# Performance work log

Hardware: AMD Instinct MI355X
Metric: run time of the kernel (lower is better)

## Reference

```python
"""Hybrid autoregressive decoder trunk: DEPTH layers with parallel head groups (Hymba-style).

Each layer: RMSNorm -> ONE combined input projection whose columns are partitioned into
  (a) MoBA block-sparse causal attention group (6 heads x 64, NoPE),
  (b) Mamba-2 SSD group (6 heads x 64, 2 B/C groups, state 128, causal depthwise conv on x/B/C,
      chunked scan, SiLU gate + gated RMSNorm),
  (c) multi-scale causal pooling group (4 channel groups x 64, trailing windows 2/4/8/16),
-> concatenation over head groups -> ONE output projection -> residual add,
then RMSNorm -> dense SwiGLU FFN -> residual add. A final RMSNorm closes the trunk.

Inputs: x (BATCH, SEQ, D_MODEL) float32 plus per-layer parameters stacked on a leading DEPTH axis.
Output: (BATCH, SEQ, D_MODEL).
"""
import math
import jax, jax.numpy as jnp
from jax import lax

D_MODEL = 1024
BATCH = 8
SEQ = 2048
DEPTH = 4

ATTN_HEADS = 6
ATTN_HEAD_DIM = 64
ATTN_WIDTH = ATTN_HEADS * ATTN_HEAD_DIM
MOBA_BLOCK = 256
MOBA_TOPK = 3
MOBA_QUERY_CHUNK = 64
SSD_HEADS = 6
SSD_HEAD_DIM = 64
SSD_WIDTH = SSD_HEADS * SSD_HEAD_DIM
SSD_GROUPS = 2
SSD_STATE = 128
SSD_CONV = 4
SSD_CHUNK = 128
XBC_WIDTH = SSD_WIDTH + 2 * SSD_GROUPS * SSD_STATE
POOL_WINDOWS = (2, 4, 8, 16)
POOL_GROUPS = len(POOL_WINDOWS)
POOL_GROUP_DIM = 64
POOL_WIDTH = POOL_GROUPS * POOL_GROUP_DIM
MIX_WIDTH = ATTN_WIDTH + SSD_WIDTH + POOL_WIDTH
IN_PROJ_WIDTH = 3 * ATTN_WIDTH + SSD_WIDTH + XBC_WIDTH + SSD_HEADS + POOL_WIDTH
FFN_HIDDEN = ((8 * D_MODEL // 3 + 255) // 256) * 256
NORM_EPS = 1e-6
NEG_INF = -1e30


def rmsnorm(x, g):
    xf = x.astype(jnp.float32)
    xf = xf * lax.rsqrt(jnp.mean(xf * xf, axis=-1, keepdims=True) + NORM_EPS)
    return xf.astype(x.dtype) * g


def causal_depthwise_conv(x, w, b):
    k_width, ch = w.shape
    y = lax.conv_general_dilated(
        x, w[:, None, :], window_strides=(1,), padding=[(k_width - 1, 0)],
        dimension_numbers=('NWC', 'WIO', 'NWC'), feature_group_count=ch)
    return y + b


def moba_attention(q, k, v):
    bsz, n_heads, seq, hd = q.shape
    n_blocks = -(-seq // MOBA_BLOCK)
    pad = n_blocks * MOBA_BLOCK - seq
    k_p = jnp.pad(k, ((0, 0), (0, 0), (0, pad), (0, 0)))
    v_p = jnp.pad(v, ((0, 0), (0, 0), (0, pad), (0, 0)))
    k_blocks = k_p.reshape(bsz, n_heads, n_blocks, MOBA_BLOCK, hd)
    v_blocks = v_p.reshape(bsz, n_heads, n_blocks, MOBA_BLOCK, hd)
    k_mean = jnp.mean(k_blocks, axis=3)
    n_sel = min(MOBA_TOPK, n_blocks)
    scale = hd ** -0.5
    b_idx = jnp.arange(bsz)[:, None, None, None]
    h_idx = jnp.arange(n_heads)[None, :, None, None]
    block_ids = jnp.arange(n_blocks)

    def query_chunk(c):
        q0 = c * MOBA_QUERY_CHUNK
        qc = lax.dynamic_slice_in_dim(q, q0, MOBA_QUERY_CHUNK, axis=2)
        blk = q0 // MOBA_BLOCK
        gate = jnp.einsum('bhqd,bhnd->bhqn', qc, k_mean).astype(jnp.float32)
        gate = jnp.where(block_ids < blk, gate, NEG_INF)
        _, idx = lax.top_k(gate, n_sel)
        valid = jnp.arange(n_sel) < blk
        k_sel = k_blocks[b_idx, h_idx, idx]
        v_sel = v_blocks[b_idx, h_idx, idx]
        s_sel = jnp.einsum('bhqd,bhqnkd->bhqnk', qc, k_sel).astype(jnp.float32) * scale
        s_sel = jnp.where(valid[:, None], s_sel, NEG_INF)
        s_sel = s_sel.reshape(bsz, n_heads, MOBA_QUERY_CHUNK, n_sel * MOBA_BLOCK)
        k_own = lax.dynamic_index_in_dim(k_blocks, blk, axis=2, keepdims=False)
        v_own = lax.dynamic_index_in_dim(v_blocks, blk, axis=2, keepdims=False)
        s_own = jnp.einsum('bhqd,bhkd->bhqk', qc, k_own).astype(jnp.float32) * scale
        q_pos = q0 + jnp.arange(MOBA_QUERY_CHUNK)
        k_pos = blk * MOBA_BLOCK + jnp.arange(MOBA_BLOCK)
        s_own = jnp.where(k_pos[None, :] <= q_pos[:, None], s_own, NEG_INF)
        p = jax.nn.softmax(jnp.concatenate([s_sel, s_own], axis=-1), axis=-1).astype(v.dtype)
        p_sel = p[..., :n_sel * MOBA_BLOCK].reshape(bsz, n_heads, MOBA_QUERY_CHUNK, n_sel, MOBA_BLOCK)
        p_own = p[..., n_sel * MOBA_BLOCK:]
        return (jnp.einsum('bhqnk,bhqnkd->bhqd', p_sel, v_sel)
                + jnp.einsum('bhqk,bhkd->bhqd', p_own, v_own))

    out = lax.map(query_chunk, jnp.arange(seq // MOBA_QUERY_CHUNK))
    return out.transpose(1, 0, 3, 2, 4).reshape(bsz, seq, n_heads * hd)


def ssd_mixer(xbc, z, dt_raw, conv_w, conv_b, dt_bias, a_log, d_skip, norm_w):
    bsz, seq, _ = xbc.shape
    n_chunks = seq // SSD_CHUNK
    rep = SSD_HEADS // SSD_GROUPS
    xbc = jax.nn.silu(causal_depthwise_conv(xbc, conv_w, conv_b)).astype(jnp.float32)
    xs, b_in, c_in = jnp.split(xbc, [SSD_WIDTH, SSD_WIDTH + SSD_GROUPS * SSD_STATE], axis=-1)
    x_h = xs.reshape(bsz, seq, SSD_HEADS, SSD_HEAD_DIM)
    b_h = jnp.repeat(b_in.reshape(bsz, seq, SSD_GROUPS, SSD_STATE), rep, axis=2)
    c_h = jnp.repeat(c_in.reshape(bsz, seq, SSD_GROUPS, SSD_STATE), rep, axis=2)
    dt = jax.nn.softplus(dt_raw.astype(jnp.float32) + dt_bias.astype(jnp.float32))
    a = -jnp.exp(a_log.astype(jnp.float32))

    def chunks(t):
        return t.reshape((bsz, n_chunks, SSD_CHUNK) + t.shape[2:])

    xdt = chunks(x_h * dt[..., None])
    b_c, c_c = chunks(b_h), chunks(c_h)
    a_cum = jnp.cumsum(chunks(dt * a).transpose(0, 3, 1, 2), axis=-1)
    causal = jnp.tril(jnp.ones((SSD_CHUNK, SSD_CHUNK), dtype=bool))
    decay = jnp.exp(jnp.where(causal, a_cum[..., :, None] - a_cum[..., None, :], -jnp.inf))
    y_diag = jnp.einsum('bclhn,bcshn,bhcls,bcshp->bclhp', c_c, b_c, decay, xdt)
    decay_to_end = jnp.exp(a_cum[..., -1:] - a_cum)
    states = jnp.einsum('bclhn,bhcl,bclhp->bchpn', b_c, decay_to_end, xdt)
    chunk_decay = jnp.exp(a_cum[..., -1])

    def step(h, inp):
        st, d = inp
        return h * d[..., None, None] + st, h

    _, prev = lax.scan(step, jnp.zeros_like(states[:, 0]),
                       (states.transpose(1, 0, 2, 3, 4), chunk_decay.transpose(2, 0, 1)))
    prev = prev.transpose(1, 0, 2, 3, 4)
    y_off = jnp.einsum('bclhn,bchpn,bhcl->bclhp', c_c, prev, jnp.exp(a_cum))
    y = (y_diag + y_off).reshape(bsz, seq, SSD_HEADS, SSD_HEAD_DIM) + x_h * d_skip.astype(jnp.float32)[:, None]
    y = y.reshape(bsz, seq, SSD_WIDTH) * jax.nn.silu(z.astype(jnp.float32))
    yg = y.reshape(bsz, seq, SSD_GROUPS, SSD_WIDTH // SSD_GROUPS)
    yg = yg * lax.rsqrt(jnp.mean(yg * yg, axis=-1, keepdims=True) + NORM_EPS)
    return (yg.reshape(bsz, seq, SSD_WIDTH) * norm_w.astype(jnp.float32)).astype(z.dtype)


def pool_mixer(p, pool_w, pool_scale):
    bsz, seq, _ = p.shape
    pg = p.astype(jnp.float32).reshape(bsz, seq, POOL_GROUPS, POOL_GROUP_DIM)
    csum = jnp.concatenate([jnp.zeros_like(pg[:, :1]), jnp.cumsum(pg, axis=1)], axis=1)
    t = jnp.arange(seq)[:, None]
    win = jnp.asarray(POOL_WINDOWS, dtype=jnp.int32)[None, :]
    start = jnp.maximum(t + 1 - win, 0)
    lower = csum[:, start, jnp.arange(POOL_GROUPS)[None, :], :]
    count = jnp.minimum(t + 1, win).astype(jnp.float32)
    mean = (csum[:, 1:] - lower) / count[None, :, :, None]
    mixed = jnp.einsum('bsgc,gcd->bsgd', mean - pg, pool_w.astype(jnp.float32))
    return (mixed.reshape(bsz, seq, POOL_WIDTH) * pool_scale.astype(jnp.float32)).astype(p.dtype)


def hybrid_layer(x, norm_mix, w_in, conv_w, conv_b, dt_bias, a_log, d_skip, ssd_norm,
                 pool_w, pool_scale, w_out, norm_ffn, w_gate_up, w_down):
    bsz, seq, _ = x.shape
    h = rmsnorm(x, norm_mix)
    u = h @ w_in
    sizes = (ATTN_WIDTH, ATTN_WIDTH, ATTN_WIDTH, SSD_WIDTH, XBC_WIDTH, SSD_HEADS, POOL_WIDTH)
    offsets = []
    acc = 0
    for s in sizes[:-1]:
        acc += s
        offsets.append(acc)
    q, k, v, z, xbc, dt_raw, p_in = jnp.split(u, offsets, axis=-1)

    def heads(t):
        return t.reshape(bsz, seq, ATTN_HEADS, ATTN_HEAD_DIM).transpose(0, 2, 1, 3)

    y_attn = moba_attention(heads(q), heads(k), heads(v))
    y_ssd = ssd_mixer(xbc, z, dt_raw, conv_w, conv_b, dt_bias, a_log, d_skip, ssd_norm)
    y_pool = pool_mixer(p_in, pool_w, pool_scale)
    x = x + jnp.concatenate([y_attn, y_ssd, y_pool], axis=-1) @ w_out
    h = rmsnorm(x, norm_ffn)
    gate, up = jnp.split(h @ w_gate_up, 2, axis=-1)
    return x + (jax.nn.silu(gate) * up) @ w_down


def setup_inputs(seed: int = 0) -> dict:
    key = jax.random.key(seed)
    ks = jax.random.split(key, 16)
    nrm = jax.random.normal
    dt0 = jnp.exp(jax.random.uniform(ks[5], (DEPTH, SSD_HEADS), minval=math.log(1e-3), maxval=math.log(1e-1)))
    return {
        'x': nrm(ks[0], (BATCH, SEQ, D_MODEL), jnp.float32),
        'norm_mix': 1.0 + 0.05 * nrm(ks[1], (DEPTH, D_MODEL), jnp.float32),
        'w_in': nrm(ks[2], (DEPTH, D_MODEL, IN_PROJ_WIDTH), jnp.float32) * D_MODEL ** -0.5,
        'conv_w': nrm(ks[3], (DEPTH, SSD_CONV, XBC_WIDTH), jnp.float32) * SSD_CONV ** -0.5,
        'conv_b': 0.02 * nrm(ks[4], (DEPTH, XBC_WIDTH), jnp.float32),
        'dt_bias': dt0 + jnp.log(-jnp.expm1(-dt0)),
        'a_log': jnp.log(jax.random.uniform(ks[6], (DEPTH, SSD_HEADS), minval=1.0, maxval=16.0)),
        'd_skip': 1.0 + 0.1 * nrm(ks[7], (DEPTH, SSD_HEADS), jnp.float32),
        'ssd_norm': 1.0 + 0.05 * nrm(ks[8], (DEPTH, SSD_WIDTH), jnp.float32),
        'pool_w': nrm(ks[9], (DEPTH, POOL_GROUPS, POOL_GROUP_DIM, POOL_GROUP_DIM), jnp.float32) * POOL_GROUP_DIM ** -0.5,
        'pool_scale': 1.0 + 0.1 * nrm(ks[10], (DEPTH, POOL_WIDTH), jnp.float32),
        'w_out': nrm(ks[11], (DEPTH, MIX_WIDTH, D_MODEL), jnp.float32) * MIX_WIDTH ** -0.5,
        'norm_ffn': 1.0 + 0.05 * nrm(ks[12], (DEPTH, D_MODEL), jnp.float32),
        'w_gate_up': nrm(ks[13], (DEPTH, D_MODEL, 2 * FFN_HIDDEN), jnp.float32) * D_MODEL ** -0.5,
        'w_down': nrm(ks[14], (DEPTH, FFN_HIDDEN, D_MODEL), jnp.float32) * FFN_HIDDEN ** -0.5,
        'norm_final': 1.0 + 0.05 * nrm(ks[15], (D_MODEL,), jnp.float32),
    }


def reference(x, norm_mix, w_in, conv_w, conv_b, dt_bias, a_log, d_skip, ssd_norm,
              pool_w, pool_scale, w_out, norm_ffn, w_gate_up, w_down, norm_final):
    for l in range(DEPTH):
        x = hybrid_layer(x, norm_mix[l], w_in[l], conv_w[l], conv_b[l], dt_bias[l], a_log[l],
                         d_skip[l], ssd_norm[l], pool_w[l], pool_scale[l], w_out[l],
                         norm_ffn[l], w_gate_up[l], w_down[l])
    return rmsnorm(x, norm_final)
```

## Files before the change

### kernel.hip

```cpp
#include <hip/hip_runtime.h>
#include <hip/hip_cooperative_groups.h>
#include <cstdio>
#include <cstdint>
namespace cg = cooperative_groups;
namespace pg8 {
#define PG8_LAS __attribute__((address_space(3)))
typedef unsigned short bf16_t;
typedef short bf16x8 __attribute__((ext_vector_type(8)));
typedef float f32x4 __attribute__((ext_vector_type(4)));
typedef unsigned u32x4 __attribute__((ext_vector_type(4)));
constexpr int BM = 256, BK = 64, HALF = 128, HTB = HALF * BK * 2  , STAGE_BYTES = 8 * HTB, NXCD = 8, WGM = 8;

__host__ __device__ __forceinline__ int lds_byte(int r, int c) { const int st = (r >> 4) * 2 + (c >> 5), rr = r & 15, cc = c & 31, ob = rr * 64 + cc * 2; return st * 1024 + (ob ^ (((ob >> 9) & 1) << 5)); }
__host__ __device__ __forceinline__ void stage_rc(int b, int& R, int& C) { const int st = b / 1024, sb = b % 1024, swz = sb ^ (((sb >> 9) & 1) << 5); R = (st >> 1) * 16 + swz / 64; C = (st & 1) * 32 + (swz % 64) / 2; }
__host__ __device__ __forceinline__ int perm32(int rho) { const int n = rho >> 4, i = rho & 15; return 8 * (i >> 2) + 4 * n + (i & 3); }

struct Unit { int pm, pn; };
struct Gemm { const bf16_t* A; const bf16_t* Bt; int M, N, K; };

struct StaticOrder {
    int nM, nN, nwg, G, c;
    __host__ __device__ void init(int M, int N, int G_, int c_) { nM = M / BM; nN = N / BM; nwg = nM * nN; G = G_; c = c_; }
    __host__ __device__ bool next(int i, Unit& u) const {
        const long L = (long)i * G + c; if (L >= nwg) return false;
// ... 174 lines not shown

#define LAS __attribute__((address_space(3)))
typedef unsigned short bf16;
typedef unsigned v4u __attribute__((ext_vector_type(4)));
typedef unsigned v2u __attribute__((ext_vector_type(2)));
typedef float f32x4 __attribute__((ext_vector_type(4)));
constexpr int BATCH = 8, SEQ = 2048, T = BATCH * SEQ, D = 1024, DEPTH = 4;
constexpr int INW = 2694, NIN = 2816, FF = 2816, NGU = 5632;
constexpr int UQ = 0, UK = 384, UV = 768, UZ = 1152, UXS = 1536, UP = 2432;
constexpr int XBC = 896;
constexpr float EPS = 1e-6f;
constexpr size_t MiB = 1u << 20;
constexpr size_t WS_CTL = 0;
constexpr size_t WS_WIN = 1 * MiB, WS_WOUT = 23 * MiB, WS_WGU = 31 * MiB, WS_WD = 75 * MiB;
constexpr size_t WS_DTW = 97 * MiB, WS_PWT = WS_DTW + 128 * 1024, WS_KM = WS_DTW + 256 * 1024, WS_CD = WS_DTW + 512 * 1024;
constexpr size_t WS_DT = 98 * MiB, WS_H = 99 * MiB, WS_U = 131 * MiB, WS_ST = 219 * MiB, WS_END = 243 * MiB;
constexpr int LDS_BYTES = 147456;
#ifndef NAIVE_ATTN
#define NAIVE_ATTN 0
#endif
#ifndef NAIVE_SSD
#define NAIVE_SSD 0
#endif
#ifndef NAIVE_POOL
#define NAIVE_POOL 0
#endif
#ifndef DUP_S
#define DUP_S 0
#endif
#ifndef SYNC_REP
#define SYNC_REP 1
#endif
constexpr int NPH = 9;
constexpr int N_PHASES = 2 + DEPTH * NPH;

__device__ __forceinline__ float bf2f(unsigned short u) { return __builtin_bit_cast(float, (unsigned)u << 16); }
__device__ __forceinline__ unsigned f2bf(float f) { unsigned u = __builtin_bit_cast(unsigned, f); return (u + 0x7fffu + ((u >> 16) & 1u)) >> 16; }
__device__ __forceinline__ unsigned pk2(float lo, float hi) { return f2bf(lo) | (f2bf(hi) << 16); }
#define SWZ_XOR(v, m) __builtin_bit_cast(float, __builtin_amdgcn_ds_swizzle(__builtin_bit_cast(int, (v)), ((m) << 10) | 0x1f))
__device__ __forceinline__ float half_sum(float v) { v += SWZ_XOR(v, 1); v += SWZ_XOR(v, 2); v += SWZ_XOR(v, 4); v += SWZ_XOR(v, 8); v += SWZ_XOR(v, 16); return v; }
__device__ __forceinline__ float wave_sum(float v) {
    v = half_sum(v);
    return __builtin_bit_cast(float, __builtin_amdgcn_readlane(__builtin_bit_cast(int, v), 0)) + __builtin_bit_cast(float, __builtin_amdgcn_readlane(__builtin_bit_cast(int, v), 32));
}
__device__ __forceinline__ float wave_max(float v) {
    v = fmaxf(v, SWZ_XOR(v, 1)); v = fmaxf(v, SWZ_XOR(v, 2)); v = fmaxf(v, SWZ_XOR(v, 4)); v = fmaxf(v, SWZ_XOR(v, 8)); v = fmaxf(v, SWZ_XOR(v, 16));
// ... 195 lines not shown
        diff[idx] = s / (float)cnt - bf2f(U[(size_t)row * NIN + UP + c]); }
    __syncthreads();
    for (int idx = tid; idx < 8 * 256; idx += 512) { const int tt = idx >> 8, dc = idx & 255, g = dc >> 6, dd = dc & 63;
        const float* w = P.in[I_POOLW] + ((size_t)(l * 4 + g) * 64) * 64 + dd; float acc = 0.f;
        for (int c = 0; c < 64; ++c) acc += diff[tt * 256 + g * 64 + c] * w[c * 64];
        MIX[(size_t)(tok0 + tt) * D + 768 + dc] = (bf16)f2bf(acc * P.in[I_POOLS][l * 256 + dc]); }
}
typedef float f32x16 __attribute__((ext_vector_type(16)));
typedef short s16x8 __attribute__((ext_vector_type(8)));
typedef short s16x4 __attribute__((ext_vector_type(4)));
typedef short v4i16_t __attribute__((ext_vector_type(4)));
#define MFMA32(a, b, c) __builtin_amdgcn_mfma_f32_32x32x16_bf16((a), (b), (c), 0, 0, 0)
__device__ __forceinline__ s16x4 lds_tr(LAS const unsigned char* p) { return __builtin_bit_cast(s16x4, __builtin_amdgcn_ds_read_tr16_b64_v4i16((LAS v4i16_t*)p)); }
__device__ __forceinline__ float xhalf_sum(float v) { float a = v, b = v; asm volatile("s_nop 1\n\tv_permlane32_swap_b32 %0, %1" : "+v"(a), "+v"(b)); return a + b; }
__device__ __forceinline__ float xhalf_max(float v) { float a = v, b = v; asm volatile("s_nop 1\n\tv_permlane32_swap_b32 %0, %1" : "+v"(a), "+v"(b)); return fmaxf(a, b); }
constexpr int AT_KS = 144;
constexpr int AT_TILE = 64 * AT_KS;
constexpr int AT_K0 = 0, AT_V0 = 2 * AT_TILE, AT_KM = 4 * AT_TILE, AT_PART = AT_KM + 8 * 64 * 4;
__device__ __forceinline__ void attn_unit(const Params& P, int b, int h, int blk, LAS unsigned char* lds, int tid, int wid, int lane) {
    const bf16* U = (const bf16*)(P.ws + WS_U); bf16* MIX = (bf16*)(P.ws + WS_H);
    const int r = lane & 31, hh = lane >> 5;
    const size_t row0 = (size_t)b * SEQ;
    LAS float* KM = (LAS float*)(lds + AT_KM);
    __syncthreads();
    if (blk >= 4) {
        LAS float* part = (LAS float*)(lds + AT_PART);
        const int d2 = tid & 31, kg = tid >> 5;
        for (int j = 0; j < blk; ++j) {
            const unsigned* kp = (const unsigned*)(U + (row0 + j * 256 + kg * 16) * NIN + UK + h * 64) + d2;
            float s0 = 0.f, s1 = 0.f;
#pragma unroll
            for (int i = 0; i < 16; ++i) { const unsigned w = kp[(size_t)i * (NIN / 2)]; s0 += bf2f(w & 0xffff); s1 += bf2f(w >> 16); }
            part[(j * 16 + kg) * 64 + 2 * d2] = s0; part[(j * 16 + kg) * 64 + 2 * d2 + 1] = s1;
        }
        __syncthreads();
        if (tid < blk * 64) { const int j = tid >> 6, d = tid & 63; float s = 0.f;
#pragma unroll
            for (int k = 0; k < 16; ++k) s += part[(j * 16 + k) * 64 + d];
            KM[j * 64 + d] = s * (1.f / 256.f); }
        __syncthreads();
    }
    const int qrow = blk * 256 + wid * 32 + r;
    s16x8 qf[4];
    { const v4u* qp = (const v4u*)(U + (row0 + qrow) * NIN + UQ + h * 64 + 8 * hh);
#pragma unroll
      for (int s = 0; s < 4; ++s) qf[s] = __builtin_bit_cast(s16x8, qp[2 * s]); }
    unsigned sel = (1u << blk) - 1u;
    if (blk >= 4) {
        float gate[8];
#pragma unroll
        for (int j = 0; j < 8; ++j) gate[j] = -3e38f;
#pragma unroll
        for (int j = 0; j < 7; ++j) if (j < blk) { float g = 0.f;
#pragma unroll
            for (int s = 0; s < 4; ++s) {
                const f32x4 k0 = *(LAS const f32x4*)(KM + j * 64 + 16 * s + 8 * hh), k1 = *(LAS const f32x4*)(KM + j * 64 + 16 * s + 8 * hh + 4);
                g += bf2f((unsigned short)qf[s][0]) * k0.x + bf2f((unsigned short)qf[s][1]) * k0.y + bf2f((unsigned short)qf[s][2]) * k0.z + bf2f((unsigned short)qf[s][3]) * k0.w
                   + bf2f((unsigned short)qf[s][4]) * k1.x + bf2f((unsigned short)qf[s][5]) * k1.y + bf2f((unsigned short)qf[s][6]) * k1.z + bf2f((unsigned short)qf[s][7]) * k1.w; }
            gate[j] = xhalf_sum(g); }
        sel = 0u;
#pragma unroll
        for (int t = 0; t < 3; ++t) { int best = 0; float bv = -3.4e38f;
#pragma unroll
            for (int j = 0; j < 8; ++j) { const bool ok = !((sel >> j) & 1u) && gate[j] > bv; bv = ok ? gate[j] : bv; best = ok ? j : best; }
            sel |= 1u << best; }
    }
    const int ntiles = 4 + 4 * blk;
    const int ldrow = tid >> 3, ldch = tid & 7;
    const bf16* kvbase = U + (row0 + ldrow) * NIN + UK + h * 64 + ldch * 8;
    const int ldoff = ldrow * AT_KS + ldch * 16;
    auto tile_key0 = [&](int i) { return i < 4 ? blk * 256 + i * 64 : (i - 4) * 64; };
    v4u kreg, vreg;
    { const bf16* p0 = kvbase + (size_t)tile_key0(0) * NIN; kreg = *(const v4u*)p0; vreg = *(const v4u*)(p0 + 384); }
    *(LAS v4u*)(lds + AT_K0 + ldoff) = kreg; *(LAS v4u*)(lds + AT_V0 + ldoff) = vreg;
    __syncthreads();
    f32x16 o0, o1;
#pragma unroll
    for (int i = 0; i < 16; ++i) { o0[i] = 0.f; o1[i] = 0.f; }
    float m = -1e30f, lsum = 0.f;
    const float SC = 0.125f * 1.44269504088896f;
    const int i16 = lane & 15, b16 = (lane >> 4) & 1;
    const int troff = (i16 >> 2) * AT_KS + (16 * b16) * 2 + 8 * (i16 & 3);
    for (int i = 0; i < ntiles; ++i) {
        const int buf = i & 1;
        if (i + 1 < ntiles) { const bf16* p1 = kvbase + (size_t)tile_key0(i + 1) * NIN; kreg = *(const v4u*)p1; vreg = *(const v4u*)(p1 + 384); }
        bool need; int jpast = -1, kt = i;
        if (i < 4) need = (64 * i <= 32 * wid + 31);
        else { jpast = (i - 4) >> 2; need = __builtin_amdgcn_ballot_w64((sel >> jpast) & 1u) != 0ull; }
        if (need) {
            LAS const unsigned char* Kt = lds + AT_K0 + buf * AT_TILE; LAS const unsigned char* Vt = lds + AT_V0 + buf * AT_TILE;
            f32x16 sA, sB;
#pragma unroll
            for (int e = 0; e < 16; ++e) { sA[e] = 0.f; sB[e] = 0.f; }
#pragma unroll
            for (int s = 0; s < 4; ++s) {
                const s16x8 ka = *(LAS const s16x8*)(Kt + r * AT_KS + 32 * s + 16 * hh);
                const s16x8 kb = *(LAS const s16x8*)(Kt + (32 + r) * AT_KS + 32 * s + 16 * hh);
                sA = MFMA32(ka, qf[s], sA); sB = MFMA32(kb, qf[s], sB);
            }
            const bool lane_on = (i < 4) || ((sel >> jpast) & 1u);
            const int qpos = 32 * wid + r;
            float mx = -1e30f;
#pragma unroll
            for (int e = 0; e < 16; ++e) {
                const int kr = (e & 3) + 8 * (e >> 2) + 4 * hh;
                float a = sA[e] * SC, c = sB[e] * SC;
                if (i < 4) { if (64 * kt + kr > qpos) a = -1e30f; if (64 * kt + 32 + kr > qpos) c = -1e30f; }
                if (!lane_on) { a = -1e30f; c = -1e30f; }
                sA[e] = a; sB[e] = c; mx = fmaxf(mx, fmaxf(a, c));
            }
            mx = xhalf_max(mx);
            const float mn = fmaxf(m, mx), alpha = __builtin_amdgcn_exp2f(m - mn);
            m = mn;
            float ps = 0.f;
#pragma unroll
            for (int e = 0; e < 16; ++e) { sA[e] = __builtin_amdgcn_exp2f(sA[e] - mn); sB[e] = __builtin_amdgcn_exp2f(sB[e] - mn); ps += sA[e] + sB[e]; }
            lsum = lsum * alpha + ps;
#pragma unroll
            for (int e = 0; e < 16; ++e) { o0[e] *= alpha; o1[e] *= alpha; }
#pragma unroll
            for (int sub = 0; sub < 2; ++sub)
#pragma unroll
                for (int s2 = 0; s2 < 2; ++s2) {
                    s16x8 pb;
#pragma unroll
                    for (int jj = 0; jj < 8; jj += 2) { const float x0 = sub ? sB[8 * s2 + jj] : sA[8 * s2 + jj], x1 = sub ? sB[8 * s2 + jj + 1] : sA[8 * s2 + jj + 1];
                        const unsigned w = pk2(x0, x1); pb[jj] = (short)(w & 0xffff); pb[jj + 1] = (short)(w >> 16); }
                    const int klo = 32 * sub + 16 * s2 + 4 * hh;
#pragma unroll
                    for (int db = 0; db < 2; ++db) {
                        const s16x4 lo = lds_tr(Vt + klo * AT_KS + troff + 64 * db), hi = lds_tr(Vt + (klo + 8) * AT_KS + troff + 64 * db);
                        const s16x8 va = __builtin_shufflevector(lo, hi, 0, 1, 2, 3, 4, 5, 6, 7);
                        if (db == 0) o0 = MFMA32(va, pb, o0); else o1 = MFMA32(va, pb, o1);
                    }
                }
        }
        if (i + 1 < ntiles) { *(LAS v4u*)(lds + AT_K0 + (buf ^ 1) * AT_TILE + ldoff) = kreg; *(LAS v4u*)(lds + AT_V0 + (buf ^ 1) * AT_TILE + ldoff) = vreg; }
        __syncthreads();
    }
    const float inv = 1.f / xhalf_sum(lsum);
    bf16* orow = MIX + (row0 + qrow) * D + h * 64 + 4 * hh;
#pragma unroll
    for (int g = 0; g < 4; ++g) {
        v2u w0, w1;
        w0.x = pk2(o0[4 * g] * inv, o0[4 * g + 1] * inv); w0.y = pk2(o0[4 * g + 2] * inv, o0[4 * g + 3] * inv);
        w1.x = pk2(o1[4 * g] * inv, o1[4 * g + 1] * inv); w1.y = pk2(o1[4 * g + 2] * inv, o1[4 * g + 3] * inv);
        *(v2u*)(orow + 8 * g) = w0; *(v2u*)(orow + 32 + 8 * g) = w1;
    }
}
constexpr int SX_S = 400, SB_S = 272;
constexpr int S_X = 0, S_B = 51200, S_C = 86016, S_PREV = 120832, S_DT = 138240, S_AC = S_DT + 1536, S_DA = S_AC + 1536;
__device__ __forceinline__ int crow16(int i, int hh) { return (i & 3) + 8 * (i >> 2) + 4 * hh; }
template <bool PHASE_A>
__device__ __forceinline__ void ssd_stage(const Params& P, int l, int b, int c, int g, LAS unsigned char* lds, int tid) {
// ... 13 lines not shown
        float w[4][8], bias[8], xw[3][8];
#pragma unroll
        for (int k = 0; k < 4; ++k) { const f32x4 a = *(const f32x4*)(cw + k * XBC), d = *(const f32x4*)(cw + k * XBC + 4);
            w[k][0] = a.x; w[k][1] = a.y; w[k][2] = a.z; w[k][3] = a.w; w[k][4] = d.x; w[k][5] = d.y; w[k][6] = d.z; w[k][7] = d.w; }
        { const f32x4 a = *(const f32x4*)cb, d = *(const f32x4*)(cb + 4); bias[0] = a.x; bias[1] = a.y; bias[2] = a.z; bias[3] = a.w; bias[4] = d.x; bias[5] = d.y; bias[6] = d.z; bias[7] = d.w; }
        const bf16* src = U + (row0 + tg * 16) * NIN + UXS + ch;
        const bool has_prev = !(c == 0 && tg == 0);
#pragma unroll
        for (int k = 0; k < 3; ++k) { v4u q = {0u, 0u, 0u, 0u}; if (has_prev) q = *(const v4u*)(src - (size_t)(3 - k) * NIN);
            xw[k][0] = bf2f(q.x & 0xffff); xw[k][1] = bf2f(q.x >> 16); xw[k][2] = bf2f(q.y & 0xffff); xw[k][3] = bf2f(q.y >> 16);
            xw[k][4] = bf2f(q.z & 0xffff); xw[k][5] = bf2f(q.z >> 16); xw[k][6] = bf2f(q.w & 0xffff); xw[k][7] = bf2f(q.w >> 16); }
        const int hh3 = cc >> 3;
        const float ac_end = acs[(cc < 24 ? hh3 : 0) * 128 + 127];
        LAS unsigned char* dst = lds + (cc < 24 ? S_X + cc * 16 : (cc < 40 ? S_B + (cc - 24) * 16 : S_C + (cc - 40) * 16));
        const int dstride = cc < 24 ? SX_S : SB_S;
#pragma unroll 1
        for (int t = 0; t < 16; ++t) {
            const v4u q = *(const v4u*)(src + (size_t)t * NIN);
            float cur[8] = {bf2f(q.x & 0xffff), bf2f(q.x >> 16), bf2f(q.y & 0xffff), bf2f(q.y >> 16), bf2f(q.z & 0xffff), bf2f(q.z >> 16), bf2f(q.w & 0xffff), bf2f(q.w >> 16)};
            const int tok = tg * 16 + t;
            float sc = 1.f;
            if (PHASE_A && cc < 24) sc = dts[hh3 * 128 + tok] * __expf(ac_end - acs[hh3 * 128 + tok]);
            float o[8];
#pragma unroll
            for (int j = 0; j < 8; ++j) { const float a = bias[j] + w[0][j] * xw[0][j] + w[1][j] * xw[1][j] + w[2][j] * xw[2][j] + w[3][j] * cur[j]; o[j] = silu(a) * sc;
                xw[0][j] = xw[1][j]; xw[1][j] = xw[2][j]; xw[2][j] = cur[j]; }
            v4u pk; pk.x = pk2(o[0], o[1]); pk.y = pk2(o[2], o[3]); pk.z = pk2(o[4], o[5]); pk.w = pk2(o[6], o[7]);
            *(LAS v4u*)(dst + tok * dstride) = pk;
        }
    }
    __syncthreads();
// ... 15 lines not shown
    for (int hh3 = 0; hh3 < 3; ++hh3) {
        const int troffX = (i16 >> 2) * SX_S + (hh3 * 64 + 32 * pt + 16 * b16) * 2 + 8 * (i16 & 3);
        f32x16 acc;
#pragma unroll
        for (int e = 0; e < 16; ++e) acc[e] = 0.f;
#pragma unroll
        for (int s = 0; s < 8; ++s) { const int k0 = 16 * s + 8 * hh;
            const s16x4 lo = lds_tr(lds + S_X + k0 * SX_S + troffX), hi = lds_tr(lds + S_X + (k0 + 4) * SX_S + troffX);
            const s16x8 xa = __builtin_shufflevector(lo, hi, 0, 1, 2, 3, 4, 5, 6, 7);
            acc = MFMA32(xa, bfr[s], acc); }
        float* S = ST + ((size_t)((b * 16 + c) * 6 + 3 * g + hh3)) * 8192;
#pragma unroll
        for (int e = 0; e < 16; ++e) S[(32 * pt + crow16(e, hh)) * 128 + 32 * nt + r] = acc[e];
    }
}
__device__ __forceinline__ void ssd_unit_b(const Params& P, int l, int b, int c, int g, LAS unsigned char* lds, int tid, int wid, int lane) {
    const float* dskip = P.in[I_DSKIP]; const float* ssdn = P.in[I_SSDN];
    asm volatile("" : "+s"(dskip), "+s"(ssdn));
    __syncthreads();
    ssd_stage<false>(P, l, b, c, g, lds, tid);
    const bf16* U = (const bf16*)(P.ws + WS_U); bf16* MIX = (bf16*)(P.ws + WS_H);
    const float* ST = (const float*)(P.ws + WS_ST); const float* CD = (const float*)(P.ws + WS_CD);
    LAS float* dts = (LAS float*)(lds + S_DT); LAS float* acs = (LAS float*)(lds + S_AC); LAS float* ssb = (LAS float*)(lds + S_DA);
    const size_t row0 = (size_t)b * SEQ + c * 128;
    const int r = lane & 31, hh = lane >> 5, lt = wid & 3, pb = wid >> 2, i16 = lane & 15, b16 = (lane >> 4) & 1;
#define CF(s) (*(LAS const s16x8*)(lds + S_C + (32 * lt + r) * SB_S + (16 * (s) + 8 * hh) * 2))
    f32x16 Y[3];
#pragma unroll
    for (int hh3 = 0; hh3 < 3; ++hh3) {
        const int h = 3 * g + hh3;
        __syncthreads();
        { f32x4 a0 = {0.f, 0.f, 0.f, 0.f}, a1 = a0, a2 = a0, a3 = a0;
          for (int cp = 0; cp < c; ++cp) { const float d = CD[(b * 16 + cp) * 6 + h]; const float* S = ST + ((size_t)((b * 16 + cp) * 6 + h)) * 8192 + tid * 4;
              a0 = a0 * d + *(const f32x4*)S; a1 = a1 * d + *(const f32x4*)(S + 2048); a2 = a2 * d + *(const f32x4*)(S + 4096); a3 = a3 * d + *(const f32x4*)(S + 6144); }
          const int p = tid >> 5, n = (tid & 31) * 4;
          v2u w; w.x = pk2(a0.x, a0.y); w.y = pk2(a0.z, a0.w); *(LAS v2u*)(lds + S_PREV + p * SB_S + n * 2) = w;
          w.x = pk2(a1.x, a1.y); w.y = pk2(a1.z, a1.w); *(LAS v2u*)(lds + S_PREV + (p + 16) * SB_S + n * 2) = w;
          w.x = pk2(a2.x, a2.y); w.y = pk2(a2.z, a2.w); *(LAS v2u*)(lds + S_PREV + (p + 32) * SB_S + n * 2) = w;
          w.x = pk2(a3.x, a3.y); w.y = pk2(a3.z, a3.w); *(LAS v2u*)(lds + S_PREV + (p + 48) * SB_S + n * 2) = w; }
        __syncthreads();
        f32x16 acc;
#pragma unroll
        for (int e = 0; e < 16; ++e) acc[e] = 0.f;
#pragma unroll
        for (int s = 0; s < 8; ++s) { const s16x8 a = *(LAS const s16x8*)(lds + S_PREV + (32 * pb + r) * SB_S + (16 * s + 8 * hh) * 2); acc = MFMA32(a, CF(s), acc); }
        const float el = __expf(acs[hh3 * 128 + 32 * lt + r]);
#pragma unroll
        for (int e = 0; e < 16; ++e) Y[hh3][e] = acc[e] * el;
    }
    for (int st = 0; st <= lt; ++st) {
        f32x16 Gt;
#pragma unroll
        for (int e = 0; e < 16; ++e) Gt[e] = 0.f;
#pragma unroll
// ... 45 lines not shown
            const f32x4 nw = *(const f32x4*)(ssdn + l * 384 + chn);
            v2u w; w.x = pk2(Y[hh3][4 * q4] * rs * nw.x, Y[hh3][4 * q4 + 1] * rs * nw.y); w.y = pk2(Y[hh3][4 * q4 + 2] * rs * nw.z, Y[hh3][4 * q4 + 3] * rs * nw.w);
            *(v2u*)(MIX + grow * D + 384 + chn) = w; }
}
constexpr int PL_S = 528;
__device__ __forceinline__ void pool_unit(const Params& P, int l, int unit, LAS unsigned char* lds, int tid, int wid, int lane) {
    const bf16* U = (const bf16*)(P.ws + WS_U); bf16* MIX = (bf16*)(P.ws + WS_H);
    const bf16* pwt = (const bf16*)(P.ws + WS_PWT) + (size_t)l * 4 * 4096;
    const float* pscale = P.in[I_POOLS]; asm volatile("" : "+s"(pscale));
    const size_t row0 = (size_t)unit * 64;
    __syncthreads();
    { const int cc = tid & 31, ts = tid >> 5, g = cc >> 3, W = 2 << g;
      const bf16* src = U + row0 * NIN + UP + cc * 8;
      f32x4 s0 = {0.f, 0.f, 0.f, 0.f}, s1 = s0;
      const int t0 = ts * 4, pos0 = (int)((row0 + t0) & (SEQ - 1));
      for (int i = 1; i < W; ++i) if (i <= pos0) { const v4u q = *(const v4u*)(src + (ptrdiff_t)(t0 - i) * NIN);
          s0.x += bf2f(q.x & 0xffff); s0.y += bf2f(q.x >> 16); s0.z += bf2f(q.y & 0xffff); s0.w += bf2f(q.y >> 16);
          s1.x += bf2f(q.z & 0xffff); s1.y += bf2f(q.z >> 16); s1.z += bf2f(q.w & 0xffff); s1.w += bf2f(q.w >> 16); }
#pragma unroll
      for (int t = 0; t < 4; ++t) {
          const int tok = t0 + t, pos = pos0 + t;
          const v4u q = *(const v4u*)(src + (size_t)tok * NIN);
          const f32x4 x0 = {bf2f(q.x & 0xffff), bf2f(q.x >> 16), bf2f(q.y & 0xffff), bf2f(q.y >> 16)}, x1 = {bf2f(q.z & 0xffff), bf2f(q.z >> 16), bf2f(q.w & 0xffff), bf2f(q.w >> 16)};
          s0 += x0; s1 += x1;
          if (t > 0 && pos - W >= 0) { const v4u o = *(const v4u*)(src + (ptrdiff_t)(tok - W) * NIN);
              const f32x4 y0 = {bf2f(o.x & 0xffff), bf2f(o.x >> 16), bf2f(o.y & 0xffff), bf2f(o.y >> 16)}, y1 = {bf2f(o.z & 0xffff), bf2f(o.z >> 16), bf2f(o.w & 0xffff), bf2f(o.w >> 16)};
              s0 -= y0; s1 -= y1; }
          const float inv = 1.f / (float)(pos + 1 < W ? pos + 1 : W);
          const f32x4 d0 = s0 * inv - x0, d1 = s1 * inv - x1;
          v4u pk; pk.x = pk2(d0.x, d0.y); pk.y = pk2(d0.z, d0.w); pk.z = pk2(d1.x, d1.y); pk.w = pk2(d1.z, d1.w);
          *(LAS v4u*)(lds + tok * PL_S + cc * 16) = pk;
// ... 96 lines not shown
#pragma unroll
    for (int i = 0; i < 16; ++i) asm volatile("" : "+s"(P.in[i]));
    int lane_; asm volatile("v_mbcnt_lo_u32_b32 %0, -1, 0\n\tv_mbcnt_hi_u32_b32 %0, -1, %0" : "=v"(lane_));
    int wid_ = wid0; asm volatile("" : "+s"(wid_));
    const int tid = wid_ * 64 + lane_;
    int bid = blockIdx.x, G = gridDim.x; asm volatile("" : "+s"(bid), "+s"(G));
    const int lane = lane_, wid = wid_;
    if constexpr (PH == 0) phase_prologue(P, lds, bid, G, tid, wid, lane);
    else if constexpr (PH == N_PHASES - 1) phase_norm(P, 0, 2, bid, G, wid, lane);
    else {
        constexpr int l = (PH - 1) / NPH, s = (PH - 1) % NPH;
        if constexpr (s == 0) phase_norm(P, l, 0, bid, G, wid, lane);
        else if constexpr (s == 1) { pg8::Gemm g{(const pg8::bf16_t*)(P.ws + WS_H), (const pg8::bf16_t*)(P.ws + WS_WIN) + (size_t)l * NIN * D, T, NIN, D};
            pg8::StaticOrder S; S.init(T, NIN, G, bid); pg8::EpiStoreBf16 E{(pg8::bf16_t*)(P.ws + WS_U), NIN};
            pg8::gemm_phase<pg8::EpiStoreBf16, pg8::StaticOrder, true, true>(lds, g, S, E, tid); }
        else if constexpr (s == 2) naive_kmean(P, bid, tid);
        else if constexpr (s == 3) {
#if NAIVE_ATTN
            for (int qi = bid * 8 + wid; qi < BATCH * 6 * SEQ; qi += G * 8) naive_attn_query(P, qi, lane);
#else
            if (G == 256) {
                for (int k = 0; k < 2; ++k) { const int u = k == 0 ? bid : 383 - bid;
                    if (k == 1 && bid >= 128) continue;
                    int t2 = tid; asm volatile("" : "+v"(t2));
                    attn_unit(P, (u % 48) / 6, (u % 48) % 6, 7 - u / 48, lds, t2, wid, t2 & 63); }
            } else for (int u = bid; u < 384; u += G) attn_unit(P, (u % 48) / 6, (u % 48) % 6, 7 - u / 48, lds, tid, wid, lane);
#endif
#if NAIVE_POOL
            for (int it = bid; it < T / 8; it += G) naive_pool(P, l, it, lds, tid);
#else
            for (int u = bid; u < T / 64; u += G) { int t2 = tid; asm volatile("" : "+v"(t2)); pool_unit(P, l, u, lds, t2, wid, t2 & 63); }
#endif
#if NAIVE_SSD
            for (int bh = bid; bh < BATCH * 6; bh += G) naive_ssd(P, l, bh, lds, tid);
#else
            for (int u = bid; u < 256; u += G) if (((u >> 1) & 15) != 15) { int t2 = tid; asm volatile("" : "+v"(t2)); ssd_unit_a(P, l, u >> 5, (u >> 1) & 15, u & 1, lds, t2, wid, t2 & 63); }
#endif
        }
        else if constexpr (s == 4) {
#if NAIVE_SSD
            naive_ssd_norm(P, l, bid, G, wid, lane);
#else
            for (int u = bid; u < 256; u += G) { int t2 = tid; asm volatile("" : "+v"(t2)); ssd_unit_b(P, l, u >> 5, (u >> 1) & 15, u & 1, lds, t2, wid, t2 & 63); }
#endif
        }
        else if constexpr (s == 5) { pg8::Gemm g{(const pg8::bf16_t*)(P.ws + WS_H), (const pg8::bf16_t*)(P.ws + WS_WOUT) + (size_t)l * D * D, T, D, D};
            pg8::StaticOrder S; S.init(T, D, G, bid); pg8::EpiResidual E{l == 0 ? P.in[I_X] : P.out, P.out, D};
            pg8::gemm_phase<pg8::EpiResidual, pg8::StaticOrder, true, true>(lds, g, S, E, tid); }
        else if constexpr (s == 6) phase_norm(P, l, 1, bid, G, wid, lane);
        else if constexpr (s == 7) { pg8::Gemm g{(const pg8::bf16_t*)(P.ws + WS_H), (const pg8::bf16_t*)(P.ws + WS_WGU) + (size_t)l * NGU * D, T, NGU, D};
            pg8::StaticOrder S; S.init(T, NGU, G, bid); pg8::EpiSwiGLU E{(pg8::bf16_t*)(P.ws + WS_U), FF};
            pg8::gemm_phase<pg8::EpiSwiGLU, pg8::StaticOrder, true, true>(lds, g, S, E, tid); }
        else { pg8::Gemm g{(const pg8::bf16_t*)(P.ws + WS_U), (const pg8::bf16_t*)(P.ws + WS_WD) + (size_t)l * D * FF, T, D, FF};
// ... 58 lines not shown
```

Before: 3.023 ms.

## Restructure MoBA attention to whole-block staging, add separate SSD state-scan phase

```diff
diff --git a/kernel.hip b/kernel.hip
--- a/kernel.hip
+++ b/kernel.hip
@@ -212,7 +212,7 @@
 constexpr size_t WS_CTL = 0;
 constexpr size_t WS_WIN = 1 * MiB, WS_WOUT = 23 * MiB, WS_WGU = 31 * MiB, WS_WD = 75 * MiB;
 constexpr size_t WS_DTW = 97 * MiB, WS_PWT = WS_DTW + 128 * 1024, WS_KM = WS_DTW + 256 * 1024, WS_CD = WS_DTW + 512 * 1024;
-constexpr size_t WS_DT = 98 * MiB, WS_H = 99 * MiB, WS_U = 131 * MiB, WS_ST = 219 * MiB, WS_END = 243 * MiB;
+constexpr size_t WS_DT = 98 * MiB, WS_H = 99 * MiB, WS_U = 131 * MiB, WS_ST = 219 * MiB, WS_PREV = 243 * MiB, WS_END = 255 * MiB;
 constexpr int LDS_BYTES = 147456;
 #ifndef NAIVE_ATTN
 #define NAIVE_ATTN 0
@@ -228,6 +228,9 @@
 #endif
 #ifndef SYNC_REP
 #define SYNC_REP 1
+#endif
+#ifndef DUP_MIX
+#define DUP_MIX 0
 #endif
 constexpr int NPH = 9;
 constexpr int N_PHASES = 2 + DEPTH * NPH;
@@ -453,14 +456,25 @@
 __device__ __forceinline__ s16x4 lds_tr(LAS const unsigned char* p) { return __builtin_bit_cast(s16x4, __builtin_amdgcn_ds_read_tr16_b64_v4i16((LAS v4i16_t*)p)); }
 __device__ __forceinline__ float xhalf_sum(float v) { float a = v, b = v; asm volatile("s_nop 1\n\tv_permlane32_swap_b32 %0, %1" : "+v"(a), "+v"(b)); return a + b; }
 __device__ __forceinline__ float xhalf_max(float v) { float a = v, b = v; asm volatile("s_nop 1\n\tv_permlane32_swap_b32 %0, %1" : "+v"(a), "+v"(b)); return fmaxf(a, b); }
+typedef float f32x2_t __attribute__((ext_vector_type(2)));
+typedef __bf16 bf16x2_t __attribute__((ext_vector_type(2)));
+__device__ __forceinline__ unsigned cvtpk(float lo, float hi) { const f32x2_t v = {lo, hi}; const bf16x2_t b = __builtin_convertvector(v, bf16x2_t); return __builtin_bit_cast(unsigned, b); }
 constexpr int AT_KS = 144;
-constexpr int AT_TILE = 64 * AT_KS;
-constexpr int AT_K0 = 0, AT_V0 = 2 * AT_TILE, AT_KM = 4 * AT_TILE, AT_PART = AT_KM + 8 * 64 * 4;
+constexpr int AT_BLK = 256 * AT_KS;
+constexpr int AT_K0 = 0, AT_V0 = AT_BLK, AT_KM = 2 * AT_BLK, AT_PART = AT_KM + 8 * 64 * 4;
 __device__ __forceinline__ void attn_unit(const Params& P, int b, int h, int blk, LAS unsigned char* lds, int tid, int wid, int lane) {
     const bf16* U = (const bf16*)(P.ws + WS_U); bf16* MIX = (bf16*)(P.ws + WS_H);
     const int r = lane & 31, hh = lane >> 5;
     const size_t row0 = (size_t)b * SEQ;
     LAS float* KM = (LAS float*)(lds + AT_KM);
+    const int ldrow = tid >> 3, ldch = tid & 7;
+    const bf16* kvbase = U + (row0 + ldrow) * NIN + UK + h * 64 + ldch * 8;
+    const int ldoff = ldrow * AT_KS + ldch * 16;
+    auto blk_key0 = [&](int i) { return i == 0 ? blk * 256 : (i - 1) * 256; };
+    v4u kreg[4], vreg[4];
+#define AT_LOAD(i) do { const bf16* p_ = kvbase + (size_t)blk_key0(i) * NIN; _Pragma("unroll") for (int j_ = 0; j_ < 4; ++j_) { kreg[j_] = *(const v4u*)(p_ + (size_t)(64 * j_) * NIN); vreg[j_] = *(const v4u*)(p_ + (size_t)(64 * j_) * NIN + 384); } } while (0)
+#define AT_STORE() do { _Pragma("unroll") for (int j_ = 0; j_ < 4; ++j_) { *(LAS v4u*)(lds + AT_K0 + 64 * j_ * AT_KS + ldoff) = kreg[j_]; *(LAS v4u*)(lds + AT_V0 + 64 * j_ * AT_KS + ldoff) = vreg[j_]; } } while (0)
+    AT_LOAD(0);
     __syncthreads();
     if (blk >= 4) {
         LAS float* part = (LAS float*)(lds + AT_PART);
@@ -477,8 +491,9 @@
 #pragma unroll
             for (int k = 0; k < 16; ++k) s += part[(j * 16 + k) * 64 + d];
             KM[j * 64 + d] = s * (1.f / 256.f); }
-        __syncthreads();
-    }
+    }
+    AT_STORE();
+    __syncthreads();
     const int qrow = blk * 256 + wid * 32 + r;
     s16x8 qf[4];
     { const v4u* qp = (const v4u*)(U + (row0 + qrow) * NIN + UQ + h * 64 + 8 * hh);
@@ -504,15 +519,6 @@
             for (int j = 0; j < 8; ++j) { const bool ok = !((sel >> j) & 1u) && gate[j] > bv; bv = ok ? gate[j] : bv; best = ok ? j : best; }
             sel |= 1u << best; }
     }
-    const int ntiles = 4 + 4 * blk;
-    const int ldrow = tid >> 3, ldch = tid & 7;
-    const bf16* kvbase = U + (row0 + ldrow) * NIN + UK + h * 64 + ldch * 8;
-    const int ldoff = ldrow * AT_KS + ldch * 16;
-    auto tile_key0 = [&](int i) { return i < 4 ? blk * 256 + i * 64 : (i - 4) * 64; };
-    v4u kreg, vreg;
-    { const bf16* p0 = kvbase + (size_t)tile_key0(0) * NIN; kreg = *(const v4u*)p0; vreg = *(const v4u*)(p0 + 384); }
-    *(LAS v4u*)(lds + AT_K0 + ldoff) = kreg; *(LAS v4u*)(lds + AT_V0 + ldoff) = vreg;
-    __syncthreads();
     f32x16 o0, o1;
 #pragma unroll
     for (int i = 0; i < 16; ++i) { o0[i] = 0.f; o1[i] = 0.f; }
@@ -520,63 +526,70 @@
     const float SC = 0.125f * 1.44269504088896f;
     const int i16 = lane & 15, b16 = (lane >> 4) & 1;
     const int troff = (i16 >> 2) * AT_KS + (16 * b16) * 2 + 8 * (i16 & 3);
-    for (int i = 0; i < ntiles; ++i) {
-        const int buf = i & 1;
-        if (i + 1 < ntiles) { const bf16* p1 = kvbase + (size_t)tile_key0(i + 1) * NIN; kreg = *(const v4u*)p1; vreg = *(const v4u*)(p1 + 384); }
-        bool need; int jpast = -1, kt = i;
-        if (i < 4) need = (64 * i <= 32 * wid + 31);
-        else { jpast = (i - 4) >> 2; need = __builtin_amdgcn_ballot_w64((sel >> jpast) & 1u) != 0ull; }
-        if (need) {
-            LAS const unsigned char* Kt = lds + AT_K0 + buf * AT_TILE; LAS const unsigned char* Vt = lds + AT_V0 + buf * AT_TILE;
-            f32x16 sA, sB;
-#pragma unroll
-            for (int e = 0; e < 16; ++e) { sA[e] = 0.f; sB[e] = 0.f; }
-#pragma unroll
-            for (int s = 0; s < 4; ++s) {
-                const s16x8 ka = *(LAS const s16x8*)(Kt + r * AT_KS + 32 * s + 16 * hh);
-                const s16x8 kb = *(LAS const s16x8*)(Kt + (32 + r) * AT_KS + 32 * s + 16 * hh);
-                sA = MFMA32(ka, qf[s], sA); sB = MFMA32(kb, qf[s], sB);
+    const int qpos = 32 * wid + r;
+    for (int bi = 0; bi <= blk; ++bi) {
+        if (bi < blk) AT_LOAD(bi + 1);
+        const int jpast = bi - 1;
+        const bool lane_on = (bi == 0) || ((sel >> jpast) & 1u);
+        const bool need_blk = (bi == 0) || (__builtin_amdgcn_ballot_w64(lane_on) != 0ull);
+        if (need_blk) {
+            const int nt = bi == 0 ? ((32 * wid + 31) >> 6) + 1 : 4;
+            for (int kt = 0; kt < nt; ++kt) {
+                LAS const unsigned char* Kt = lds + AT_K0 + kt * 64 * AT_KS; LAS const unsigned char* Vt = lds + AT_V0 + kt * 64 * AT_KS;
+                f32x16 sA, sB;
+#pragma unroll
+                for (int e = 0; e < 16; ++e) { sA[e] = 0.f; sB[e] = 0.f; }
+#pragma unroll
+                for (int s = 0; s < 4; ++s) {
+                    const s16x8 ka = *(LAS const s16x8*)(Kt + r * AT_KS + 32 * s + 16 * hh);
+                    const s16x8 kb = *(LAS const s16x8*)(Kt + (32 + r) * AT_KS + 32 * s + 16 * hh);
+                    sA = MFMA32(ka, qf[s], sA); sB = MFMA32(kb, qf[s], sB);
+                }
+                if (bi == 0 && kt == nt - 1) {
+#pragma unroll
+                    for (int e = 0; e < 16; ++e) { const int kr = (e & 3) + 8 * (e >> 2) + 4 * hh;
+                        if (64 * kt + kr > qpos) sA[e] = -3e38f; if (64 * kt + 32 + kr > qpos) sB[e] = -3e38f; }
+                }
+                float mx = fmaxf(sA[0], sB[0]);
+#pragma unroll
+                for (int e = 1; e < 16; ++e) mx = fmaxf(mx, fmaxf(sA[e], sB[e]));
+                mx = lane_on ? mx * SC : -1e30f;
+                mx = xhalf_max(mx);
+                const float mn = fmaxf(m, mx);
+                const float nb = lane_on ? -mn : -3e38f;
+                if (__builtin_amdgcn_ballot_w64(mn > m) != 0ull) {
+                    const float alpha = __builtin_amdgcn_exp2f(m - mn);
+                    lsum *= alpha;
+#pragma unroll
+                    for (int e = 0; e < 16; ++e) { o0[e] *= alpha; o1[e] *= alpha; }
+                    m = mn;
+                }
+                float ps = 0.f;
+#pragma unroll
+                for (int e = 0; e < 16; ++e) { sA[e] = __builtin_amdgcn_exp2f(__builtin_fmaf(sA[e], SC, nb)); sB[e] = __builtin_amdgcn_exp2f(__builtin_fmaf(sB[e], SC, nb)); ps += sA[e] + sB[e]; }
+                lsum += ps;
+#pragma unroll
+                for (int sub = 0; sub < 2; ++sub)
+#pragma unroll
+                    for (int s2 = 0; s2 < 2; ++s2) {
+                        s16x8 pb;
+#pragma unroll
+                        for (int jj = 0; jj < 8; jj += 2) { const float x0 = sub ? sB[8 * s2 + jj] : sA[8 * s2 + jj], x1 = sub ? sB[8 * s2 + jj + 1] : sA[8 * s2 + jj + 1];
+                            const unsigned w = cvtpk(x0, x1); pb[jj] = (short)(w & 0xffff); pb[jj + 1] = (short)(w >> 16); }
+                        const int klo = 32 * sub + 16 * s2 + 4 * hh;
+#pragma unroll
+                        for (int db = 0; db < 2; ++db) {
+                            const s16x4 lo = lds_tr(Vt + klo * AT_KS + troff + 64 * db), hi = lds_tr(Vt + (klo + 8) * AT_KS + troff + 64 * db);
+                            const s16x8 va = __builtin_shufflevector(lo, hi, 0, 1, 2, 3, 4, 5, 6, 7);
+                            if (db == 0) o0 = MFMA32(va, pb, o0); else o1 = MFMA32(va, pb, o1);
+                        }
+                    }
             }
-            const bool lane_on = (i < 4) || ((sel >> jpast) & 1u);
-            const int qpos = 32 * wid + r;
-            float mx = -1e30f;
-#pragma unroll
-            for (int e = 0; e < 16; ++e) {
-                const int kr = (e & 3) + 8 * (e >> 2) + 4 * hh;
-                float a = sA[e] * SC, c = sB[e] * SC;
-                if (i < 4) { if (64 * kt + kr > qpos) a = -1e30f; if (64 * kt + 32 + kr > qpos) c = -1e30f; }
-                if (!lane_on) { a = -1e30f; c = -1e30f; }
-                sA[e] = a; sB[e] = c; mx = fmaxf(mx, fmaxf(a, c));
-            }
-            mx = xhalf_max(mx);
-            const float mn = fmaxf(m, mx), alpha = __builtin_amdgcn_exp2f(m - mn);
-            m = mn;
-            float ps = 0.f;
-#pragma unroll
-            for (int e = 0; e < 16; ++e) { sA[e] = __builtin_amdgcn_exp2f(sA[e] - mn); sB[e] = __builtin_amdgcn_exp2f(sB[e] - mn); ps += sA[e] + sB[e]; }
-            lsum = lsum * alpha + ps;
-#pragma unroll
-            for (int e = 0; e < 16; ++e) { o0[e] *= alpha; o1[e] *= alpha; }
-#pragma unroll
-            for (int sub = 0; sub < 2; ++sub)
-#pragma unroll
-                for (int s2 = 0; s2 < 2; ++s2) {
-                    s16x8 pb;
-#pragma unroll
-                    for (int jj = 0; jj < 8; jj += 2) { const float x0 = sub ? sB[8 * s2 + jj] : sA[8 * s2 + jj], x1 = sub ? sB[8 * s2 + jj + 1] : sA[8 * s2 + jj + 1];
-                        const unsigned w = pk2(x0, x1); pb[jj] = (short)(w & 0xffff); pb[jj + 1] = (short)(w >> 16); }
-                    const int klo = 32 * sub + 16 * s2 + 4 * hh;
-#pragma unroll
-                    for (int db = 0; db < 2; ++db) {
-                        const s16x4 lo = lds_tr(Vt + klo * AT_KS + troff + 64 * db), hi = lds_tr(Vt + (klo + 8) * AT_KS + troff + 64 * db);
-                        const s16x8 va = __builtin_shufflevector(lo, hi, 0, 1, 2, 3, 4, 5, 6, 7);
-                        if (db == 0) o0 = MFMA32(va, pb, o0); else o1 = MFMA32(va, pb, o1);
-                    }
-                }
-        }
-        if (i + 1 < ntiles) { *(LAS v4u*)(lds + AT_K0 + (buf ^ 1) * AT_TILE + ldoff) = kreg; *(LAS v4u*)(lds + AT_V0 + (buf ^ 1) * AT_TILE + ldoff) = vreg; }
-        __syncthreads();
-    }
+        }
+        if (bi < blk) { __syncthreads(); AT_STORE(); __syncthreads(); }
+    }
+#undef AT_LOAD
+#undef AT_STORE
     const float inv = 1.f / xhalf_sum(lsum);
     bf16* orow = MIX + (row0 + qrow) * D + h * 64 + 4 * hh;
 #pragma unroll
@@ -620,7 +633,7 @@
         const float ac_end = acs[(cc < 24 ? hh3 : 0) * 128 + 127];
         LAS unsigned char* dst = lds + (cc < 24 ? S_X + cc * 16 : (cc < 40 ? S_B + (cc - 24) * 16 : S_C + (cc - 40) * 16));
         const int dstride = cc < 24 ? SX_S : SB_S;
-#pragma unroll 1
+#pragma unroll
         for (int t = 0; t < 16; ++t) {
             const v4u q = *(const v4u*)(src + (size_t)t * NIN);
             float cur[8] = {bf2f(q.x & 0xffff), bf2f(q.x >> 16), bf2f(q.y & 0xffff), bf2f(q.y >> 16), bf2f(q.z & 0xffff), bf2f(q.z >> 16), bf2f(q.w & 0xffff), bf2f(q.w >> 16)};
@@ -666,13 +679,29 @@
         for (int e = 0; e < 16; ++e) S[(32 * pt + crow16(e, hh)) * 128 + 32 * nt + r] = acc[e];
     }
 }
+__device__ __forceinline__ void ssd_scan(const Params& P, int bid, int G, int tid) {
+    const float* ST = (const float*)(P.ws + WS_ST); const float* CD = (const float*)(P.ws + WS_CD); bf16* PV = (bf16*)(P.ws + WS_PREV);
+    for (int it = bid * 512 + tid; it < BATCH * 6 * 2048; it += G * 512) {
+        const int bh = it >> 11, e4 = (it & 2047) * 4, b = bh / 6, h = bh % 6;
+        f32x4 sv[15]; float dv[15];
+#pragma unroll
+        for (int c = 0; c < 15; ++c) { sv[c] = *(const f32x4*)(ST + ((size_t)((b * 16 + c) * 6 + h)) * 8192 + e4); dv[c] = CD[(b * 16 + c) * 6 + h]; }
+        f32x4 acc = {0.f, 0.f, 0.f, 0.f};
+#pragma unroll
+        for (int c = 0; c < 16; ++c) {
+            v2u w; w.x = pk2(acc.x, acc.y); w.y = pk2(acc.z, acc.w);
+            *(v2u*)(PV + ((size_t)((b * 16 + c) * 6 + h)) * 8192 + e4) = w;
+            if (c < 15) acc = acc * dv[c] + sv[c];
+        }
+    }
+}
 __device__ __forceinline__ void ssd_unit_b(const Params& P, int l, int b, int c, int g, LAS unsigned char* lds, int tid, int wid, int lane) {
     const float* dskip = P.in[I_DSKIP]; const float* ssdn = P.in[I_SSDN];
     asm volatile("" : "+s"(dskip), "+s"(ssdn));
     __syncthreads();
     ssd_stage<false>(P, l, b, c, g, lds, tid);
     const bf16* U = (const bf16*)(P.ws + WS_U); bf16* MIX = (bf16*)(P.ws + WS_H);
-    const float* ST = (const float*)(P.ws + WS_ST); const float* CD = (const float*)(P.ws + WS_CD);
+    const bf16* PV = (const bf16*)(P.ws + WS_PREV);
     LAS float* dts = (LAS float*)(lds + S_DT); LAS float* acs = (LAS float*)(lds + S_AC); LAS float* ssb = (LAS float*)(lds + S_DA);
     const size_t row0 = (size_t)b * SEQ + c * 128;
     const int r = lane & 31, hh = lane >> 5, lt = wid & 3, pb = wid >> 2, i16 = lane & 15, b16 = (lane >> 4) & 1;
@@ -682,14 +711,9 @@
     for (int hh3 = 0; hh3 < 3; ++hh3) {
         const int h = 3 * g + hh3;
         __syncthreads();
-        { f32x4 a0 = {0.f, 0.f, 0.f, 0.f}, a1 = a0, a2 = a0, a3 = a0;
-          for (int cp = 0; cp < c; ++cp) { const float d = CD[(b * 16 + cp) * 6 + h]; const float* S = ST + ((size_t)((b * 16 + cp) * 6 + h)) * 8192 + tid * 4;
-              a0 = a0 * d + *(const f32x4*)S; a1 = a1 * d + *(const f32x4*)(S + 2048); a2 = a2 * d + *(const f32x4*)(S + 4096); a3 = a3 * d + *(const f32x4*)(S + 6144); }
-          const int p = tid >> 5, n = (tid & 31) * 4;
-          v2u w; w.x = pk2(a0.x, a0.y); w.y = pk2(a0.z, a0.w); *(LAS v2u*)(lds + S_PREV + p * SB_S + n * 2) = w;
-          w.x = pk2(a1.x, a1.y); w.y = pk2(a1.z, a1.w); *(LAS v2u*)(lds + S_PREV + (p + 16) * SB_S + n * 2) = w;
-          w.x = pk2(a2.x, a2.y); w.y = pk2(a2.z, a2.w); *(LAS v2u*)(lds + S_PREV + (p + 32) * SB_S + n * 2) = w;
-          w.x = pk2(a3.x, a3.y); w.y = pk2(a3.z, a3.w); *(LAS v2u*)(lds + S_PREV + (p + 48) * SB_S + n * 2) = w; }
+        { const v4u* src = (const v4u*)(PV + ((size_t)((b * 16 + c) * 6 + h)) * 8192) + tid;
+          const v4u q0 = src[0], q1 = src[512];
+          *(LAS v4u*)(lds + S_PREV + (tid >> 4) * SB_S + (tid & 15) * 16) = q0; *(LAS v4u*)(lds + S_PREV + (32 + (tid >> 4)) * SB_S + (tid & 15) * 16) = q1; }
         __syncthreads();
         f32x16 acc;
 #pragma unroll
@@ -765,7 +789,8 @@
       const bf16* src = U + row0 * NIN + UP + cc * 8;
       f32x4 s0 = {0.f, 0.f, 0.f, 0.f}, s1 = s0;
       const int t0 = ts * 4, pos0 = (int)((row0 + t0) & (SEQ - 1));
-      for (int i = 1; i < W; ++i) if (i <= pos0) { const v4u q = *(const v4u*)(src + (ptrdiff_t)(t0 - i) * NIN);
+#pragma unroll
+      for (int i = 1; i < 16; ++i) if (i < W && i <= pos0) { const v4u q = *(const v4u*)(src + (ptrdiff_t)(t0 - i) * NIN);
           s0.x += bf2f(q.x & 0xffff); s0.y += bf2f(q.x >> 16); s0.z += bf2f(q.y & 0xffff); s0.w += bf2f(q.y >> 16);
           s1.x += bf2f(q.z & 0xffff); s1.y += bf2f(q.z >> 16); s1.z += bf2f(q.w & 0xffff); s1.w += bf2f(q.w >> 16); }
 #pragma unroll
@@ -892,14 +917,13 @@
         else if constexpr (s == 1) { pg8::Gemm g{(const pg8::bf16_t*)(P.ws + WS_H), (const pg8::bf16_t*)(P.ws + WS_WIN) + (size_t)l * NIN * D, T, NIN, D};
             pg8::StaticOrder S; S.init(T, NIN, G, bid); pg8::EpiStoreBf16 E{(pg8::bf16_t*)(P.ws + WS_U), NIN};
             pg8::gemm_phase<pg8::EpiStoreBf16, pg8::StaticOrder, true, true>(lds, g, S, E, tid); }
-        else if constexpr (s == 2) naive_kmean(P, bid, tid);
-        else if constexpr (s == 3) {
+        else if constexpr (s == 2) {
 #if NAIVE_ATTN
             for (int qi = bid * 8 + wid; qi < BATCH * 6 * SEQ; qi += G * 8) naive_attn_query(P, qi, lane);
 #else
             if (G == 256) {
-                for (int k = 0; k < 2; ++k) { const int u = k == 0 ? bid : 383 - bid;
-                    if (k == 1 && bid >= 128) continue;
+                for (int k = 0; k < 2 * (1 + (DUP_MIX & 1)); ++k) { const int u = (k & 1) == 0 ? bid : 383 - bid;
+                    if ((k & 1) == 1 && bid >= 128) continue;
                     int t2 = tid; asm volatile("" : "+v"(t2));
                     attn_unit(P, (u % 48) / 6, (u % 48) % 6, 7 - u / 48, lds, t2, wid, t2 & 63); }
             } else for (int u = bid; u < 384; u += G) attn_unit(P, (u % 48) / 6, (u % 48) % 6, 7 - u / 48, lds, tid, wid, lane);
@@ -907,14 +931,15 @@
 #if NAIVE_POOL
             for (int it = bid; it < T / 8; it += G) naive_pool(P, l, it, lds, tid);
 #else
-            for (int u = bid; u < T / 64; u += G) { int t2 = tid; asm volatile("" : "+v"(t2)); pool_unit(P, l, u, lds, t2, wid, t2 & 63); }
+            for (int rp = 0; rp < 1 + ((DUP_MIX >> 1) & 1); ++rp) for (int u = bid; u < T / 64; u += G) { int t2 = tid; asm volatile("" : "+v"(t2)); pool_unit(P, l, u, lds, t2, wid, t2 & 63); }
 #endif
 #if NAIVE_SSD
             for (int bh = bid; bh < BATCH * 6; bh += G) naive_ssd(P, l, bh, lds, tid);
 #else
-            for (int u = bid; u < 256; u += G) if (((u >> 1) & 15) != 15) { int t2 = tid; asm volatile("" : "+v"(t2)); ssd_unit_a(P, l, u >> 5, (u >> 1) & 15, u & 1, lds, t2, wid, t2 & 63); }
-#endif
-        }
+            for (int rp = 0; rp < 1 + ((DUP_MIX >> 2) & 1); ++rp) for (int u = bid; u < 256; u += G) if (((u >> 1) & 15) != 15) { int t2 = tid; asm volatile("" : "+v"(t2)); ssd_unit_a(P, l, u >> 5, (u >> 1) & 15, u & 1, lds, t2, wid, t2 & 63); }
+#endif
+        }
+        else if constexpr (s == 3) ssd_scan(P, bid, G, tid);
         else if constexpr (s == 4) {
 #if NAIVE_SSD
             naive_ssd_norm(P, l, bid, G, wid, lane);
```

New measurement: 2.724 ms. 9.9% less time.
